# Kernel optimization log

Measured on AMD Instinct MI355X. Metric: run time of the kernel, lower is better.

## Reference

```python
import math
import jax, jax.numpy as jnp
from jax import lax
import numpy as np

D_MODEL = 1024
BATCH = 8
SEQ = 2048
DEPTH = 4
DEC_BATCH = 128
DEC_SEQ = 1
PAST_LEN = 16384

MIX_WIDTH = D_MODEL
HG_WIDTH = 3 * D_MODEL // 8
HG_DK = 64
HG_DV = 64
HG_HEADS = HG_WIDTH // HG_DV
RET_WIDTH = 3 * D_MODEL // 8
RET_DV = 64
RET_HEADS = RET_WIDTH // RET_DV
RET_DK = RET_DV // 2
RET_QK = RET_HEADS * RET_DK
S5_WIDTH = MIX_WIDTH - HG_WIDTH - RET_WIDTH
S5_GROUP = 16
S5_GROUPS = S5_WIDTH // S5_GROUP
S5_STATE = 64
D_FF = 4 * D_MODEL
IN_WIDTH = 4 * HG_WIDTH + 2 * RET_QK + 2 * RET_WIDTH + S5_WIDTH
CHUNK = 16
ROPE_BASE = 10000.0
EPS = 1e-5
ALPHA = (2.0 * DEPTH) ** 0.25
BETA = (8.0 * DEPTH) ** -0.25


def _layer_norm(x, w, b):
    xf = x.astype(jnp.float32)
    mu = jnp.mean(xf, -1, keepdims=True)
    var = jnp.mean(jnp.square(xf - mu), -1, keepdims=True)
    return ((xf - mu) * lax.rsqrt(var + EPS) * w + b).astype(x.dtype)


def _rotary(x, pos):
    half = x.shape[-1] // 2
    inv = ROPE_BASE ** (-jnp.arange(half, dtype=jnp.float32) / half)
    ang = pos[:, None] * inv[None, :]
    cos = jnp.cos(ang)[:, None, :]
    sin = jnp.sin(ang)[:, None, :]
    x1, x2 = x[..., :half], x[..., half:]
    return jnp.concatenate([x1 * cos - x2 * sin, x1 * sin + x2 * cos], axis=-1)


def _chunked_gated_linear(q, k, v, log_f, s0):
    bsz, t, h, _ = q.shape
    dv = v.shape[-1]
    q, k, v, log_f = [a.astype(jnp.float32) for a in (q, k, v, log_f)]
    pad = (-t) % CHUNK
    if pad:
        cfg = ((0, 0), (0, pad), (0, 0), (0, 0))
        q, k, v, log_f = [jnp.pad(a, cfg) for a in (q, k, v, log_f)]
    n = (t + pad) // CHUNK

    def chunks(a):
        return a.reshape(bsz, n, CHUNK, h, a.shape[-1])

    q, k, v, log_f = chunks(q), chunks(k), chunks(v), chunks(log_f)
    b = jnp.cumsum(log_f, axis=2)
    causal = jnp.tril(jnp.ones((CHUNK, CHUNK), dtype=bool))[None, None, :, :, None, None]
    diff = b[:, :, :, None] - b[:, :, None, :]
    rel = jnp.where(causal, jnp.exp(jnp.where(causal, diff, 0.0)), 0.0)
    scores = jnp.einsum('bntshk,bnthk,bnshk->bnhts', rel, q, k)
    o_intra = jnp.einsum('bnhts,bnshv->bnthv', scores, v)
    q_dec = q * jnp.exp(b)
    k_dec = k * jnp.exp(b[:, :, -1:] - b)
    chunk_decay = jnp.exp(b[:, :, -1])

    def step(state, inp):
        qd, kd, vc, cd = inp
        o = jnp.einsum('bthk,bhkv->bthv', qd, state)
        state = cd[..., None] * state + jnp.einsum('bshk,bshv->bhkv', kd, vc)
        return state, o

    xs = tuple(jnp.moveaxis(a, 1, 0) for a in (q_dec, k_dec, v, chunk_decay))
    s_final, o_inter = lax.scan(step, s0.astype(jnp.float32), xs)
    o = o_intra + jnp.moveaxis(o_inter, 0, 1)
    o = o.reshape(bsz, n * CHUNK, h, dv)[:, :t]
    return o, s_final.astype(s0.dtype)


def _s5_combine(e1, e2):
    a1r, a1i, b1r, b1i = e1
    a2r, a2i, b2r, b2i = e2
    return (a2r * a1r - a2i * a1i,
            a2r * a1i + a2i * a1r,
            a2r * b1r - a2i * b1i + b2r,
            a2r * b1i + a2i * b1r + b2i)


def _s5_scan(u, log_dt, a_re, a_im, b_re, b_im, c_re, c_im, d, x0_re, x0_im):
    bsz, t, _ = u.shape
    f32 = jnp.float32
    uf = u.astype(f32).reshape(bsz, t, S5_GROUPS, S5_GROUP)
    a_re, a_im = a_re.astype(f32), a_im.astype(f32)
    dt = jnp.exp(log_dt.astype(f32))[:, None]
    mag = jnp.exp(dt * a_re)
    ab_re = mag * jnp.cos(dt * a_im)
    ab_im = mag * jnp.sin(dt * a_im)
    den = a_re * a_re + a_im * a_im
    nr = ab_re - 1.0
    g_re = (nr * a_re + ab_im * a_im) / den
    g_im = (ab_im * a_re - nr * a_im) / den
    b_re, b_im = b_re.astype(f32), b_im.astype(f32)
    bb_re = g_re[..., None] * b_re - g_im[..., None] * b_im
    bb_im = g_re[..., None] * b_im + g_im[..., None] * b_re
    bu_re = jnp.einsum('btgc,gnc->btgn', uf, bb_re)
    bu_im = jnp.einsum('btgc,gnc->btgn', uf, bb_im)
    x0r, x0i = x0_re.astype(f32), x0_im.astype(f32)
    bu_re = bu_re.at[:, 0].add(ab_re * x0r - ab_im * x0i)
    bu_im = bu_im.at[:, 0].add(ab_re * x0i + ab_im * x0r)
    ar = jnp.broadcast_to(ab_re, bu_re.shape)
    ai = jnp.broadcast_to(ab_im, bu_re.shape)
    _, _, xr, xi = lax.associative_scan(_s5_combine, (ar, ai, bu_re, bu_im), axis=1)
    y = (jnp.einsum('gcn,btgn->btgc', c_re.astype(f32), xr)
         - jnp.einsum('gcn,btgn->btgc', c_im.astype(f32), xi))
    y = y.reshape(bsz, t, S5_WIDTH) + d * uf.reshape(bsz, t, S5_WIDTH)
    return y, xr[:, -1].astype(x0_re.dtype), xi[:, -1].astype(x0_im.dtype)


def _layer(x, pos, s_hg, s_rt, s_re, s_im, w_in, lb, hg_norm_w, ret_norm_w,
           s5_log_dt, s5_a_re, s5_a_im, s5_b_re, s5_b_im, s5_c_re, s5_c_im, s5_d,
           s5_glu_w, s5_glu_b, w_out, ln1_w, ln1_b, w_up, w_down, ln2_w, ln2_b):
    f32 = jnp.float32
    bsz, t, _ = x.shape
    proj = jnp.einsum('btd,de->bte', x, w_in)
    sizes = [HG_WIDTH] * 4 + [RET_QK] * 2 + [RET_WIDTH] * 2 + [S5_WIDTH]
    cuts = [int(c) for c in np.cumsum(sizes)[:-1]]
    hq, hf, hi, hg, rq, rk, rv, rg, su = jnp.split(proj, cuts, axis=-1)

    def heads(a, nh):
        return a.reshape(bsz, t, nh, -1)

    lbf = lb.astype(f32)
    zf = hf.astype(f32)
    f_gate = lbf + (1.0 - lbf) * jax.nn.sigmoid(zf)
    log_f = jnp.log(f_gate)
    k_hg = (1.0 - lbf) * jax.nn.sigmoid(-zf)
    o_hg, s_hg_new = _chunked_gated_linear(heads(jax.nn.silu(hq), HG_HEADS), heads(k_hg, HG_HEADS),
                                           heads(hi, HG_HEADS), heads(log_f, HG_HEADS), s_hg)
    o_hg = o_hg * lax.rsqrt(jnp.mean(jnp.square(o_hg), -1, keepdims=True) + EPS)
    o_hg = o_hg * hg_norm_w * jax.nn.silu(heads(hg, HG_HEADS).astype(f32))
    o_hg = o_hg.reshape(bsz, t, HG_WIDTH)

    q_r = _rotary(heads(rq, RET_HEADS).astype(f32), pos)
    k_r = _rotary(heads(rk, RET_HEADS).astype(f32), pos) * (RET_DK ** -0.5)
    log_gamma = jnp.log1p(-jnp.exp2(-5.0 - jnp.arange(RET_HEADS, dtype=f32)))
    log_f_r = jnp.broadcast_to(log_gamma[:, None], (bsz, t, RET_HEADS, RET_DK))
    o_rt, s_rt_new = _chunked_gated_linear(q_r, k_r, heads(rv, RET_HEADS), log_f_r, s_rt)
    mu = jnp.mean(o_rt, -1, keepdims=True)
    var = jnp.mean(jnp.square(o_rt - mu), -1, keepdims=True)
    o_rt = (o_rt - mu) * lax.rsqrt(var + EPS) * ret_norm_w.reshape(RET_HEADS, RET_DV)
    o_rt = o_rt * jax.nn.silu(heads(rg, RET_HEADS).astype(f32))
    o_rt = o_rt.reshape(bsz, t, RET_WIDTH)

    y5, s_re_new, s_im_new = _s5_scan(su, s5_log_dt, s5_a_re, s5_a_im, s5_b_re, s5_b_im,
                                      s5_c_re, s5_c_im, s5_d, s_re, s_im)
    y5 = jax.nn.gelu(y5)
    y5 = y5 * jax.nn.sigmoid(y5 @ s5_glu_w + s5_glu_b)

    mixed = jnp.concatenate([o_hg, o_rt, y5], axis=-1).astype(x.dtype) @ w_out
    x = _layer_norm(ALPHA * x + mixed, ln1_w, ln1_b)
    ff = jnp.square(jax.nn.relu(x @ w_up)) @ w_down
    x = _layer_norm(ALPHA * x + ff, ln2_w, ln2_b)
    return x, s_hg_new, s_rt_new, s_re_new, s_im_new


def setup_inputs(seed: int = 0) -> dict:
    key = jax.random.key(seed)
    ks = jax.random.split(key, 32)
    f32 = jnp.float32

    def nrm(k, shape, scale):
        return scale * jax.random.normal(k, shape, f32)

    n_idx = jnp.arange(S5_STATE, dtype=f32)
    return {
        "x_prompt": nrm(ks[0], (BATCH, SEQ, D_MODEL), 1.0),
        "x_sample": nrm(ks[1], (DEC_BATCH, DEC_SEQ, D_MODEL), 1.0),
        "state_hgrn": nrm(ks[2], (DEPTH, DEC_BATCH, HG_HEADS, HG_DK, HG_DV), 0.3),
        "state_ret": nrm(ks[3], (DEPTH, DEC_BATCH, RET_HEADS, RET_DK, RET_DV), 1.0),
        "state_s5_re": nrm(ks[4], (DEPTH, DEC_BATCH, S5_GROUPS, S5_STATE), 0.3),
        "state_s5_im": nrm(ks[5], (DEPTH, DEC_BATCH, S5_GROUPS, S5_STATE), 0.3),
        "w_in": nrm(ks[6], (DEPTH, D_MODEL, IN_WIDTH), D_MODEL ** -0.5),
        "hgrn_lb_logits": nrm(ks[7], (DEPTH, HG_WIDTH), 0.1),
        "hgrn_norm_w": 1.0 + nrm(ks[8], (DEPTH, HG_DV), 0.02),
        "ret_norm_w": 1.0 + nrm(ks[9], (DEPTH, RET_WIDTH), 0.02),
        "s5_log_dt": jax.random.uniform(ks[10], (DEPTH, S5_GROUPS), f32, math.log(1e-3), math.log(1e-1)),
        "s5_a_re": -0.5 + nrm(ks[11], (DEPTH, S5_GROUPS, S5_STATE), 0.01),
        "s5_a_im": math.pi * n_idx + nrm(ks[12], (DEPTH, S5_GROUPS, S5_STATE), 0.01),
        "s5_b_re": nrm(ks[13], (DEPTH, S5_GROUPS, S5_STATE, S5_GROUP), (2 * S5_GROUP) ** -0.5),
        "s5_b_im": nrm(ks[14], (DEPTH, S5_GROUPS, S5_STATE, S5_GROUP), (2 * S5_GROUP) ** -0.5),
        "s5_c_re": nrm(ks[15], (DEPTH, S5_GROUPS, S5_GROUP, S5_STATE), (2 * S5_STATE) ** -0.5),
        "s5_c_im": nrm(ks[16], (DEPTH, S5_GROUPS, S5_GROUP, S5_STATE), (2 * S5_STATE) ** -0.5),
        "s5_d": nrm(ks[17], (DEPTH, S5_WIDTH), 0.5),
        "s5_glu_w": nrm(ks[18], (DEPTH, S5_WIDTH, S5_WIDTH), S5_WIDTH ** -0.5),
        "s5_glu_b": nrm(ks[19], (DEPTH, S5_WIDTH), 0.01),
        "w_out": nrm(ks[20], (DEPTH, MIX_WIDTH, D_MODEL), BETA * MIX_WIDTH ** -0.5),
        "ln1_w": 1.0 + nrm(ks[21], (DEPTH, D_MODEL), 0.02),
        "ln1_b": nrm(ks[22], (DEPTH, D_MODEL), 0.02),
        "w_up": nrm(ks[23], (DEPTH, D_MODEL, D_FF), D_MODEL ** -0.5),
        "w_down": nrm(ks[24], (DEPTH, D_FF, D_MODEL), BETA * D_FF ** -0.5),
        "ln2_w": 1.0 + nrm(ks[25], (DEPTH, D_MODEL), 0.02),
        "ln2_b": nrm(ks[26], (DEPTH, D_MODEL), 0.02),
    }


def reference(x_prompt, x_sample, state_hgrn, state_ret, state_s5_re, state_s5_im,
              w_in, hgrn_lb_logits, hgrn_norm_w, ret_norm_w, s5_log_dt, s5_a_re, s5_a_im,
              s5_b_re, s5_b_im, s5_c_re, s5_c_im, s5_d, s5_glu_w, s5_glu_b, w_out,
              ln1_w, ln1_b, w_up, w_down, ln2_w, ln2_b):
    f32 = jnp.float32
    lb_prob = jax.nn.softmax(hgrn_lb_logits.astype(f32), axis=0)
    lower_bounds = jnp.cumsum(lb_prob, axis=0) - lb_prob[0:1]

    bp, tp, _ = x_prompt.shape
    pos_p = jnp.arange(tp, dtype=f32)
    pos_s = PAST_LEN + jnp.arange(x_sample.shape[1], dtype=f32)
    zero_hg = jnp.zeros((bp, HG_HEADS, HG_DK, HG_DV), f32)
    zero_rt = jnp.zeros((bp, RET_HEADS, RET_DK, RET_DV), f32)
    zero_s5 = jnp.zeros((bp, S5_GROUPS, S5_STATE), f32)

    yp, ys = x_prompt, x_sample
    hg_p, rt_p, re_p, im_p = [], [], [], []
    hg_s, rt_s, re_s, im_s = [], [], [], []
# ... rest of the reference not shown
```

## Files before the change

kernel.hip:

```cpp
#include <hip/hip_runtime.h>
#include <hip/hip_cooperative_groups.h>
#include <cstdio>
#include <cstdint>
namespace cg = cooperative_groups;
namespace pg8 {
#define PG8_LAS __attribute__((address_space(3)))
typedef unsigned short bf16_t;
typedef short bf16x8 __attribute__((ext_vector_type(8)));
typedef float f32x4 __attribute__((ext_vector_type(4)));
typedef unsigned u32x4 __attribute__((ext_vector_type(4)));
constexpr int BM = 256, BK = 64, HALF = 128, HTB = HALF * BK * 2  , STAGE_BYTES = 8 * HTB, NXCD = 8, WGM = 8;

__host__ __device__ __forceinline__ int lds_byte(int r, int c) { const int st = (r >> 4) * 2 + (c >> 5), rr = r & 15, cc = c & 31, ob = rr * 64 + cc * 2; return st * 1024 + (ob ^ (((ob >> 9) & 1) << 5)); }
__host__ __device__ __forceinline__ void stage_rc(int b, int& R, int& C) { const int st = b / 1024, sb = b % 1024, swz = sb ^ (((sb >> 9) & 1) << 5); R = (st >> 1) * 16 + swz / 64; C = (st & 1) * 32 + (swz % 64) / 2; }
__host__ __device__ __forceinline__ int perm32(int rho) { const int n = rho >> 4, i = rho & 15; return 8 * (i >> 2) + 4 * n + (i & 3); }

struct Unit { int pm, pn; };
struct Gemm { const bf16_t* A; const bf16_t* Bt; int M, N, K; };

struct StaticOrder {
    int nM, nN, nwg, G, c;
    __host__ __device__ void init(int M, int N, int G_, int c_) { nM = M / BM; nN = N / BM; nwg = nM * nN; G = G_; c = c_; }
    __host__ __device__ bool next(int i, Unit& u) const {
        const long L = (long)i * G + c; if (L >= nwg) return false;
// ... 72 lines not shown
            PG8_LDA(At, 0, 1); PG8_STAGE(PG8_SB(0, 0), b2, voffB); PG8_STAGE(PG8_SB(0, 1), b2 + hstep, voffB); PG8_STAGE(PG8_SA(0, 0), a2, voffA);
            PG8_WAIT_V(8); PG8_WAIT_L(0); PG8_BAR; PG8_MMA(1, 0, At, B0); PG8_MMA(1, 1, At, B1); PG8_BAR; PG8_SCHED;
            PG8_LDB(B0, 1, 0); PG8_LDB(B1, 1, 1); PG8_SCHED; PG8_LDA(At, 1, 0); PG8_STAGE(PG8_SA(0, 1), a2 + hstep, voffA);
            PG8_WAIT_V(8); PG8_WAIT_L(0); PG8_BAR; PG8_MMA(0, 0, At, B0); PG8_MMA(0, 1, At, B1); PG8_BAR; PG8_SCHED;
            PG8_LDA(At, 1, 1); PG8_STAGE(PG8_SB(1, 0), b3, voffB); PG8_STAGE(PG8_SB(1, 1), b3 + hstep, voffB); PG8_STAGE(PG8_SA(1, 0), a3, voffA);
            PG8_WAIT_V(8); PG8_WAIT_L(0); PG8_BAR; PG8_MMA(1, 0, At, B0); PG8_MMA(1, 1, At, B1); PG8_BAR; PG8_SCHED;
            } else {
            PG8_LDB(B0, 0, 0); PG8_SCHED; PG8_LDA(At, 0, 0); PG8_STAGE(PG8_SA(1, 1), a1 + hstep, voffA);
            PG8_WAIT_L(8); PG8_BAR; PG8_WAIT_L(0); PG8_MMA(0, 0, At, B0); PG8_BAR; PG8_SCHED;
            PG8_LDB(B1, 0, 1); PG8_STAGE(PG8_SB(0, 0), b2, voffB);
            PG8_BAR; PG8_WAIT_L(0); PG8_MMA(0, 1, At, B1); PG8_BAR;
            PG8_LDA(At, 0, 1); PG8_STAGE(PG8_SA(0, 0), a2, voffA);
            PG8_BAR; PG8_WAIT_L(0); PG8_MMA(1, 0, At, B0); PG8_BAR; PG8_SCHED;
            PG8_STAGE(PG8_SB(0, 1), b2 + hstep, voffB);
            PG8_WAIT_V(6); PG8_BAR; PG8_MMA(1, 1, At, B1); PG8_BAR;
            PG8_LDB(B0, 1, 0); PG8_SCHED; PG8_LDA(At, 1, 0); PG8_STAGE(PG8_SA(0, 1), a2 + hstep, voffA);
            PG8_WAIT_L(8); PG8_BAR; PG8_WAIT_L(0); PG8_MMA(0, 0, At, B0); PG8_BAR; PG8_SCHED;
            PG8_LDB(B1, 1, 1); PG8_STAGE(PG8_SB(1, 0), b3, voffB);
            PG8_BAR; PG8_WAIT_L(0); PG8_MMA(0, 1, At, B1); PG8_BAR;
            PG8_LDA(At, 1, 1); PG8_STAGE(PG8_SA(1, 0), a3, voffA);
            PG8_BAR; PG8_WAIT_L(0); PG8_MMA(1, 0, At, B0); PG8_BAR; PG8_SCHED;
            PG8_STAGE(PG8_SB(1, 1), b3 + hstep, voffB);
            PG8_WAIT_V(6); PG8_BAR; PG8_MMA(1, 1, At, B1); PG8_BAR;
            }
        }
        if constexpr (ALIGN_EPI) { if (wr == 0) PG8_BAR; }
        if constexpr (!Epi::AFTER_DRAIN) { int l_e; asm volatile("v_mbcnt_lo_u32_b32 %0, -1, 0\n\tv_mbcnt_hi_u32_b32 %0, -1, %0" : "=v"(l_e)); const int fr_e = l_e & 15, fq_e = l_e >> 4;
            E(acc, cur, wr, wc, fr_e, fq_e); S.done(cur); }
        if (!has_next) break;
#pragma unroll
        for (int a = 0; a < 2; ++a)
#pragma unroll
            for (int b = 0; b < 2; ++b)
#pragma unroll
                for (int m = 0; m < 4; ++m)
#pragma unroll
                    for (int n = 0; n < 2; ++n) acc[a][b][m][n] = (f32x4){0.f, 0.f, 0.f, 0.f};
        cur = nxt; cA = nA; cB = nB; ++ui;
        if constexpr (ALIGN_EPI) { if (wr == 1) PG8_BAR; }
    }
    PG8_WAIT_V(0);
    if constexpr (!ALIGN_EPI) { if (wr == 0) PG8_BAR; }
    PG8_BAR;
    if constexpr (Epi::AFTER_DRAIN) { E.fused(acc, cur, wr, wc, fr, fq, lds, wid, lane); S.done(cur); }
#undef PG8_SA
#undef PG8_SB
#undef PG8_STAGE
#undef PG8_LDA
#undef PG8_LDB
#undef PG8_MMA
#undef PG8_WAIT_V
#undef PG8_WAIT_L
#undef PG8_BAR
#undef PG8_SCHED
}
}

#define LAS __attribute__((address_space(3)))
#define DEVI __device__ __forceinline__
typedef unsigned short bf16_t;
typedef short bf16x8 __attribute__((ext_vector_type(8)));
typedef short bf16x4 __attribute__((ext_vector_type(4)));
typedef float f32x4 __attribute__((ext_vector_type(4)));
typedef float f32x2 __attribute__((ext_vector_type(2)));
typedef unsigned u32x4 __attribute__((ext_vector_type(4)));
typedef unsigned u32x2 __attribute__((ext_vector_type(2)));
typedef __bf16 bf16v2 __attribute__((ext_vector_type(2)));
using pg8::Unit;

constexpr int DM = 1024, NP = 16384, NS = 128, MT = NP + NS, SEQ = 2048, NBATCH = 8, DEPTH = 4;
constexpr int INW = 2944, INP = 3072, FF = 4096;
constexpr int C_HQ = 0, C_HF = 384, C_HI = 768, C_HGG = 1152, C_RQ = 1536, C_RK = 1728, C_RV = 1920, C_RG = 2304, C_SU = 2688;
constexpr float LN_EPS = 1e-5f;
constexpr float ALPHA = 1.6817928305074290f;
constexpr int NSEG = 32, SEGL = 64;
constexpr int NU_HG = NBATCH * 6 * NSEG, NU_RT = NBATCH * 6 * NSEG, NU_S5 = NBATCH * 16 * NSEG;

constexpr size_t O_YP = 0, O_YS = 16777216, O_HGP = 16908288, O_RTP = 17694720, O_S5RP = 18087936, O_S5IP = 18120704,
                 O_HGS = 18153472, O_RTS = 30736384, O_S5RS = 37027840, O_S5IS = 37552128;
constexpr size_t MiB = 1u << 20;
constexpr size_t WS_ROPE = 0, WS_LB = 0x48000, WS_APOW = 0x50000, WS_GT = 0xE0000, WS_BB = 0xF0000, WS_CM = 0x130000;
constexpr size_t WS_WIN = 2 * MiB, WS_WOUT = 26 * MiB, WS_WUP = 34 * MiB, WS_WDN = 66 * MiB, WS_WGLU = 98 * MiB;
constexpr size_t WS_XB = 99 * MiB, WS_PROJ = 132 * MiB, WS_MIX = WS_PROJ + (size_t)MT * INP * 2, WS_HID = WS_PROJ;
constexpr size_t WS_Y5 = 262 * MiB, WS_SHG = 271 * MiB, WS_DHG = 295 * MiB, WS_SRT = 296 * MiB, WS_XS5 = 308 * MiB, WS_END = 310 * MiB;
static_assert(WS_MIX + (size_t)MT * DM * 2 <= WS_Y5, "ws map");
constexpr int LDS_BYTES = 147456;

struct Args { const float* in[27]; float* out; unsigned char* ws; };

DEVI float bf2f(bf16_t b) { return __uint_as_float(((unsigned)b) << 16); }
DEVI unsigned pk2(float lo, float hi) { f32x2 v = {lo, hi}; bf16v2 b = __builtin_convertvector(v, bf16v2); return __builtin_bit_cast(unsigned, b); }
DEVI bf16_t f2bf1(float f) { return (bf16_t)(pk2(f, 0.f) & 0xffffu); }
DEVI bf16x4 cvt4(f32x4 v) { u32x2 w; w.x = pk2(v[0], v[1]); w.y = pk2(v[2], v[3]); return __builtin_bit_cast(bf16x4, w); }
DEVI float rcpf(float x) { return __builtin_amdgcn_rcpf(x); }
DEVI float siluf(float x) { return x * rcpf(1.f + __expf(-x)); }
template <int C> DEVI float dpp_f(float x) { return __int_as_float(__builtin_amdgcn_update_dpp(0, __float_as_int(x), C, 0xF, 0xF, false)); }
DEVI float row16_sum(float v) { v += dpp_f<0x128>(v); v += dpp_f<0x124>(v); v += dpp_f<0x122>(v); v += dpp_f<0x121>(v); return v; }
DEVI float rdlane(float v, int l) { return __int_as_float(__builtin_amdgcn_readlane(__float_as_int(v), l)); }
DEVI float wave_sum(float v) { v = row16_sum(v); return (rdlane(v, 0) + rdlane(v, 16)) + (rdlane(v, 32) + rdlane(v, 48)); }
DEVI float bperm(float v, int src) { return __int_as_float(__builtin_amdgcn_ds_bpermute(src << 2, __float_as_int(v))); }
template <int D> DEVI float dpp_shr(float x) { return __int_as_float(__builtin_amdgcn_update_dpp(0, __float_as_int(x), 0x110 + D, 0xF, 0xF, false)); }
#define MFMA16(a, b, c) __builtin_amdgcn_mfma_f32_16x16x16bf16_1k((a), (b), (c), 0, 0, 0)
#define LDSW() asm volatile("s_waitcnt lgkmcnt(0)" ::: "memory")
DEVI int hw_lane() { int l; asm volatile("v_mbcnt_lo_u32_b32 %0, -1, 0\n\tv_mbcnt_hi_u32_b32 %0, -1, %0" : "=v"(l)); return l; }

template <int ACT> struct EpiBf {
    static constexpr bool PERM = true, AFTER_DRAIN = false;
    bf16_t* O; int ldc; int coff; const bf16_t* Y; const float* bias;
    DEVI void apply8(int row, int col, f32x4 v0, f32x4 v1) const {
        if (ACT == 2) {
#pragma unroll
            for (int i = 0; i < 4; ++i) { float a = fmaxf(v0[i], 0.f), b = fmaxf(v1[i], 0.f); v0[i] = a * a; v1[i] = b * b; }
        }
        if (ACT == 3) {
            const u32x4 yw = *(const u32x4*)(Y + (size_t)row * 256 + col);
            const f32x4 b0 = *(const f32x4*)(bias + col), b1 = *(const f32x4*)(bias + col + 4);
#pragma unroll
            for (int i = 0; i < 4; ++i) {
                const unsigned w0 = yw[i >> 1], w1 = yw[2 + (i >> 1)];
                const float y0 = (i & 1) ? __uint_as_float(w0 & 0xffff0000u) : __uint_as_float(w0 << 16);
                const float y1 = (i & 1) ? __uint_as_float(w1 & 0xffff0000u) : __uint_as_float(w1 << 16);
                v0[i] = y0 * rcpf(1.f + __expf(-(v0[i] + b0[i])));
                v1[i] = y1 * rcpf(1.f + __expf(-(v1[i] + b1[i])));
            }
        }
        u32x4 w; w.x = pk2(v0[0], v0[1]); w.y = pk2(v0[2], v0[3]); w.z = pk2(v1[0], v1[1]); w.w = pk2(v1[2], v1[3]);
        *(u32x4*)(O + (size_t)row * ldc + coff + col) = w;
    }
    DEVI void operator()(const f32x4 (&acc)[2][2][4][2], const Unit& u, int wr, int wc, int fr, int fq) const {
        const int row0 = u.pm * 256 + wr * 64 + fr, col0 = u.pn * 256 + wc * 32 + 8 * fq;
#pragma unroll
        for (int ai = 0; ai < 2; ++ai)
#pragma unroll
            for (int m = 0; m < 4; ++m)
#pragma unroll
                for (int bj = 0; bj < 2; ++bj) { apply8(row0 + ai * 128 + m * 16, col0 + bj * 128, acc[ai][bj][m][0], acc[ai][bj][m][1]); if (ACT == 3) asm volatile("" ::: "memory"); }
    }
    DEVI void elem4(int row, int col, f32x4 v) const {
        if (ACT == 2) {
#pragma unroll
            for (int i = 0; i < 4; ++i) { float a = fmaxf(v[i], 0.f); v[i] = a * a; }
        }
        if (ACT == 3) {
            const u32x2 yw = *(const u32x2*)(Y + (size_t)row * 256 + col);
            const f32x4 b0 = *(const f32x4*)(bias + col);
#pragma unroll
            for (int i = 0; i < 4; ++i) {
                const unsigned w0 = yw[i >> 1];
                const float y0 = (i & 1) ? __uint_as_float(w0 & 0xffff0000u) : __uint_as_float(w0 << 16);
                v[i] = y0 * rcpf(1.f + __expf(-(v[i] + b0[i])));
            }
        }
        u32x2 w; w.x = pk2(v[0], v[1]); w.y = pk2(v[2], v[3]);
        *(u32x2*)(O + (size_t)row * ldc + coff + col) = w;
    }
};
struct EpiRes {
    static constexpr bool PERM = false, AFTER_DRAIN = false;
    const float* base; float* out; const float* sbase; float* sout;
    DEVI void operator()(const f32x4 (&acc)[2][2][4][2], const Unit& u, int wr, int wc, int fr, int fq) const {
        const int row0 = u.pm * 256 + wr * 64 + fr, col0 = u.pn * 256 + wc * 32 + 4 * fq;
#pragma unroll
        for (int ai = 0; ai < 2; ++ai)
#pragma unroll
            for (int m = 0; m < 4; ++m) {
                const size_t ro = (size_t)(row0 + ai * 128 + m * 16) * DM;
#pragma unroll
                for (int bj = 0; bj < 2; ++bj)
#pragma unroll
                    for (int n = 0; n < 2; ++n) {
                        const size_t o = ro + col0 + bj * 128 + n * 16;
                        const f32x4 b = *(const f32x4*)(base + o);
                        *(f32x4*)(out + o) = b * ALPHA + acc[ai][bj][m][n];
                    }
                asm volatile("" ::: "memory");
            }
    }
    DEVI void elem4(int row, int col, f32x4 v) const {
        const size_t o = (size_t)(row - NP) * DM + col;
        const f32x4 b = *(const f32x4*)(sbase + o);
        *(f32x4*)(sout + o) = b * ALPHA + v;
    }
};

template <class Epi> DEVI void sample_gemm(const bf16_t* A, const bf16_t* Bt, int N, int K, const Epi& E, int wave, int bx, int Gp) {
    const int lane = hw_lane();
    const int fr = lane & 15, fq = lane >> 4;
// ... 390 lines not shown
    for (int i = gt; i < 48 * 4096; i += ngt) {
        const int bh = i >> 12, e = i & 4095, k = e >> 6; float run = 0.f;
#pragma unroll 8
        for (int s = 0; s < NSEG; ++s) { const size_t u = (size_t)bh * NSEG + s; const float sl = SHG[u * 4096 + e], d = DHG[u * 64 + k]; SHG[u * 4096 + e] = run; run = d * run + sl; }
        a.out[O_HGP + ((size_t)layer * 48 + bh) * 4096 + e] = run;
    }
    for (int i = gt; i < 48 * 2048; i += ngt) {
        const int bh = i >> 11, e = i & 2047, h = bh % 6; float run = 0.f;
        const float d = __expf(64.f * log1pf(-exp2f(-5.f - (float)h)));
#pragma unroll 8
        for (int s = 0; s < NSEG; ++s) { const size_t u = (size_t)bh * NSEG + s; const float sl = SRT[u * 2048 + e]; SRT[u * 2048 + e] = run; run = d * run + sl; }
        a.out[O_RTP + ((size_t)layer * 48 + bh) * 2048 + e] = run;
    }
    for (int i = gt; i < 128 * 64; i += ngt) {
        const int bg = i >> 6, n = i & 63, g = bg & 15; const f32x2 a64 = APOW[(size_t)((layer * 16 + g) * 17 + 16) * 64 + n];
        float rr = 0.f, ri = 0.f;
#pragma unroll 8
        for (int s = 0; s < NSEG; ++s) { float* p = XS5 + ((size_t)bg * NSEG + s) * 128; const float lr = p[n], li = p[64 + n]; p[n] = rr; p[64 + n] = ri;
            const float nr = a64[0] * rr - a64[1] * ri + lr, ni = a64[0] * ri + a64[1] * rr + li; rr = nr; ri = ni; }
        a.out[O_S5RP + ((size_t)layer * 128 + bg) * 64 + n] = rr; a.out[O_S5IP + ((size_t)layer * 128 + bg) * 64 + n] = ri;
    }
    const bf16_t* PROJ = (const bf16_t*)(ws + WS_PROJ); bf16_t* MIX = (bf16_t*)(ws + WS_MIX); bf16_t* Y5 = (bf16_t*)(ws + WS_Y5);
    const f32x2* ROPE = (const f32x2*)(ws + WS_ROPE);
    for (int u = gw; u < 768 + 768 + 2048; u += ngw) {
        if (u < 768) {
            const int b = u / 6, h = u % 6; const bf16_t* pr = PROJ + (size_t)(NP + b) * INP;
            const float lb = ((const float*)(ws + WS_LB))[layer * 384 + h * 64 + lane], oml = 1.f - lb;
            float z = bf2f(pr[C_HF + h * 64 + lane]); z = fminf(fmaxf(z, -30.f), 30.f);
            const float e = __expf(-z), sg = rcpf(1.f + e), fk = lb + oml * sg, kk = oml * e * sg, qk = siluf(bf2f(pr[C_HQ + h * 64 + lane]));
            const float vv = bf2f(pr[C_HI + h * 64 + lane]);
            const float* s0 = a.in[2] + (((size_t)layer * 128 + b) * 6 + h) * 4096; float* s1 = a.out + O_HGS + (((size_t)layer * 128 + b) * 6 + h) * 4096;
            float o = 0.f;
#pragma unroll 8
            for (int k = 0; k < 64; ++k) { const float f = rdlane(fk, k), kv = rdlane(kk, k), q = rdlane(qk, k); const float s = f * s0[k * 64 + lane] + kv * vv; s1[k * 64 + lane] = s; o += q * s; }
            const float ss = wave_sum(o * o) * (1.f / 64.f);
            const float gte = siluf(bf2f(pr[C_HGG + h * 64 + lane]));
            MIX[(size_t)(NP + b) * DM + h * 64 + lane] = f2bf1(o * rsqrtf(ss + LN_EPS) * a.in[8][layer * 64 + lane] * gte);
        } else if (u < 1536) {
            const int v_ = u - 768, b = v_ / 6, h = v_ % 6; const bf16_t* pr = PROJ + (size_t)(NP + b) * INP;
            const float gam = 1.f - exp2f(-5.f - (float)h);
            const int kl = lane & 31, i = kl & 15; const bool lo = kl < 16; const f32x2 cs = ROPE[2048 * 16 + i];
            const float xk = bf2f(pr[C_RK + h * 32 + kl]), xkp = bf2f(pr[C_RK + h * 32 + (kl ^ 16)]);
            const float xq = bf2f(pr[C_RQ + h * 32 + kl]), xqp = bf2f(pr[C_RQ + h * 32 + (kl ^ 16)]);
            const float kk = (lo ? xk * cs[0] - xkp * cs[1] : xkp * cs[1] + xk * cs[0]) * 0.17677669529663687f;
            const float qk = lo ? xq * cs[0] - xqp * cs[1] : xqp * cs[1] + xq * cs[0];
            const float vv = bf2f(pr[C_RV + h * 64 + lane]);
            const float* s0 = a.in[3] + (((size_t)layer * 128 + b) * 6 + h) * 2048; float* s1 = a.out + O_RTS + (((size_t)layer * 128 + b) * 6 + h) * 2048;
            float o = 0.f;
#pragma unroll 8
            for (int k = 0; k < 32; ++k) { const float kv = rdlane(kk, k), q = rdlane(qk, k); const float s = gam * s0[k * 64 + lane] + kv * vv; s1[k * 64 + lane] = s; o += q * s; }
            const float mu = wave_sum(o) * (1.f / 64.f), d = o - mu, var = wave_sum(d * d) * (1.f / 64.f);
            const float gte = siluf(bf2f(pr[C_RG + h * 64 + lane]));
            MIX[(size_t)(NP + b) * DM + 384 + h * 64 + lane] = f2bf1(d * rsqrtf(var + LN_EPS) * a.in[9][layer * 384 + h * 64 + lane] * gte);
        } else {
            const int v_ = u - 1536, b = v_ >> 4, g = v_ & 15, lgi = layer * 16 + g; const bf16_t* pr = PROJ + (size_t)(NP + b) * INP;
            const f32x2 gt_ = ((const f32x2*)(ws + WS_GT))[lgi * 64 + lane], ab = APOW[(size_t)(lgi * 17) * 64 + lane];
            const float* bre = a.in[13] + ((size_t)lgi * 64 + lane) * 16; const float* bim = a.in[14] + ((size_t)lgi * 64 + lane) * 16;
            float uu[16], bur = 0.f, bui = 0.f;
#pragma unroll
            for (int c = 0; c < 16; ++c) { uu[c] = bf2f(pr[C_SU + g * 16 + c]); const float br = bre[c], bi = bim[c]; bur += (gt_[0] * br - gt_[1] * bi) * uu[c]; bui += (gt_[0] * bi + gt_[1] * br) * uu[c]; }
            const size_t so = (((size_t)layer * 128 + b) * 16 + g) * 64 + lane;
            const float x0r = a.in[4][so], x0i = a.in[5][so];
            const float x1r = ab[0] * x0r - ab[1] * x0i + bur, x1i = ab[0] * x0i + ab[1] * x0r + bui;
            a.out[O_S5RS + so] = x1r; a.out[O_S5IS + so] = x1i;
            float ymine = 0.f;
#pragma unroll
            for (int c = 0; c < 16; ++c) {
                const float cr = a.in[15][((size_t)lgi * 16 + c) * 64 + lane], ci = a.in[16][((size_t)lgi * 16 + c) * 64 + lane];
                const float y = wave_sum(cr * x1r - ci * x1i) + a.in[17][layer * 256 + g * 16 + c] * uu[c];
                if (lane == c) ymine = y;
            }
            if (lane < 16) { const float x = ymine; Y5[(size_t)(NP + b) * 256 + g * 16 + lane] = f2bf1(x * rcpf(1.f + __expf(-1.5957691216057308f * (x + 0.044715f * x * x * x)))); }
        }
    }
}

__global__ void __launch_bounds__(512, 2) fwd_megakernel(Args args) {
    extern __shared__ __attribute__((aligned(16))) unsigned char lds_raw[];
    cg::grid_group grid = cg::this_grid();
    LAS unsigned char* lds = (LAS unsigned char*)lds_raw;
    const int wave = __builtin_amdgcn_readfirstlane((int)threadIdx.x >> 6); const int lane = 0;
    const int G = gridDim.x, gw = blockIdx.x * 8 + wave, ngw = G * 8;
    unsigned char* const ws0 = args.ws;

#ifndef NO_PRO
    prologue(args, lds, wave, lane, gw, ngw);
#endif
    grid.sync();

    for (int l = 0; l < DEPTH; ++l) {
#define LP() int lp = l; asm volatile("" : "+s"(lp)); int wv = wave; asm volatile("" : "+s"(wv)); int bx = blockIdx.x; asm volatile("" : "+s"(bx)); int Gp = G; asm volatile("" : "+s"(Gp)); unsigned char* ws = ws0; asm volatile("" : "+s"(ws)); \
    bf16_t* XB = (bf16_t*)(ws + WS_XB); bf16_t* PROJ = (bf16_t*)(ws + WS_PROJ); bf16_t* MIX = (bf16_t*)(ws + WS_MIX); bf16_t* HID = (bf16_t*)(ws + WS_HID); bf16_t* Y5 = (bf16_t*)(ws + WS_Y5); (void)XB; (void)PROJ; (void)MIX; (void)HID; (void)Y5
        {
            LP(); const bf16_t* WIN = (const bf16_t*)(ws + WS_WIN) + (size_t)lp * INP * DM;
            pg8::Gemm g{XB, WIN, NP, INP, DM}; pg8::StaticOrder S; S.init(NP, INP, Gp, bx);
            EpiBf<0> E{PROJ, INP, 0, nullptr, nullptr};
#ifndef NO_GEMM
            pg8::gemm_phase<EpiBf<0>, pg8::StaticOrder, true, true>(lds, g, S, E, wv);
#endif
#ifndef NO_SG
            sample_gemm(XB, WIN, INW, DM, E, wv, bx, Gp);
#endif
        }
        grid.sync();
        { LP(); mixer_pass<false>(args, ws, lds, wv, lane, bx * 8 + wv, Gp * 8, lp); }
        grid.sync();

#ifndef NO_PB
        { LP(); mixer_pass_b(args, ws, wv, lane, bx * 8 + wv, Gp * 8, lp); }
#endif

        grid.sync();
        { LP(); mixer_pass<true>(args, ws, lds, wv, lane, bx * 8 + wv, Gp * 8, lp); }
        grid.sync();
        {
            LP(); const bf16_t* WGLU = (const bf16_t*)(ws + WS_WGLU) + (size_t)lp * 256 * 256;
            pg8::Gemm g{Y5, WGLU, NP, 256, 256}; pg8::StaticOrder S; S.init(NP, 256, Gp, bx);
            EpiBf<3> E{MIX, DM, 768, Y5, args.in[19] + lp * 256};
#ifndef NO_GEMM
            pg8::gemm_phase<EpiBf<3>, pg8::StaticOrder, true, true>(lds, g, S, E, wv);
#endif
#ifndef NO_SG
            sample_gemm(Y5, WGLU, 256, 256, E, wv, bx, Gp);
#endif
        }
        grid.sync();
        {
            LP(); const bf16_t* WOUT = (const bf16_t*)(ws + WS_WOUT) + (size_t)lp * DM * DM;
            pg8::Gemm g{MIX, WOUT, NP, DM, DM}; pg8::StaticOrder S; S.init(NP, DM, Gp, bx);
            EpiRes E{lp == 0 ? args.in[0] : args.out, args.out, lp == 0 ? args.in[1] : args.out + O_YS, args.out + O_YS};
#ifndef NO_GEMM
            pg8::gemm_phase<EpiRes, pg8::StaticOrder, true, true>(lds, g, S, E, wv);
#endif
#ifndef NO_SG
            sample_gemm(MIX, WOUT, DM, DM, E, wv, bx, Gp);
#endif
        }
        grid.sync();
        { LP(); ln_phase(args.out, args.in[21] + lp * DM, args.in[22] + lp * DM, XB, lane, bx * 8 + wv, Gp * 8); }
        grid.sync();
        {
            LP(); const bf16_t* WUP = (const bf16_t*)(ws + WS_WUP) + (size_t)lp * FF * DM;
            pg8::Gemm g{XB, WUP, NP, FF, DM}; pg8::StaticOrder S; S.init(NP, FF, Gp, bx);
            EpiBf<2> E{HID, FF, 0, nullptr, nullptr};
#ifndef NO_GEMM
            pg8::gemm_phase<EpiBf<2>, pg8::StaticOrder, true, true>(lds, g, S, E, wv);
#endif
#ifndef NO_SG
            sample_gemm(XB, WUP, FF, DM, E, wv, bx, Gp);
#endif
        }
        grid.sync();
        {
            LP(); const bf16_t* WDN = (const bf16_t*)(ws + WS_WDN) + (size_t)lp * DM * FF;
            pg8::Gemm g{HID, WDN, NP, DM, FF}; pg8::StaticOrder S; S.init(NP, DM, Gp, bx);
            EpiRes E{args.out, args.out, args.out + O_YS, args.out + O_YS};
#ifndef NO_GEMM
            pg8::gemm_phase<EpiRes, pg8::StaticOrder, true, true>(lds, g, S, E, wv);
#endif
#ifndef NO_SG
            sample_gemm(HID, WDN, DM, FF, E, wv, bx, Gp);
#endif
        }
        grid.sync();
        { LP(); ln_phase(args.out, args.in[25] + lp * DM, args.in[26] + lp * DM, XB, lane, bx * 8 + wv, Gp * 8); }
        if (l + 1 < DEPTH) grid.sync();
#undef LP
    }
}

extern "C" void kernel_launch(void* const* d_in, const int* in_sizes, int n_in, void* d_out, int out_size, void* d_ws, size_t ws_size, hipStream_t stream) {
    static int grid = 0;
    if (grid == 0) {
        int dev = 0, cus = 0, per_cu = 0;
        hipGetDevice(&dev);
        hipDeviceGetAttribute(&cus, hipDeviceAttributeMultiprocessorCount, dev);
        hipFuncSetAttribute((const void*)fwd_megakernel, hipFuncAttributeMaxDynamicSharedMemorySize, LDS_BYTES);
        hipOccupancyMaxActiveBlocksPerMultiprocessor(&per_cu, (const void*)fwd_megakernel, 512, LDS_BYTES);
        if (per_cu < 1) { fprintf(stderr, "kernel_launch: occupancy query says %d blocks per CU\n", per_cu); per_cu = 1; }
        (void)hipGetLastError();
        grid = cus;
        if (n_in != 27 || ws_size < WS_END) fprintf(stderr, "kernel_launch: unexpected n_in %d / ws_size %zu\n", n_in, ws_size);
    }
    Args a{};
    for (int i = 0; i < 27; ++i) a.in[i] = (const float*)d_in[i];
    a.out = (float*)d_out; a.ws = (unsigned char*)d_ws;
    void* kargs[] = {&a};
    hipError_t e = hipLaunchCooperativeKernel((const void*)fwd_megakernel, dim3(grid), dim3(512), kargs, LDS_BYTES, stream);
    if (e != hipSuccess) fprintf(stderr, "cooperative launch failed: %s (grid %d)\n", hipGetErrorString(e), grid);
}
```

Measured before the change: 4.181 ms.

## Replace cooperative grid.sync with hierarchical per-XCD atomic barrier

Replaces the cooperative-groups grid.sync between phases with a custom two-level barrier. Blocks first arrive on a per-XCD counter, then one leader per XCD arrives on a top-level counter, so most of the spinning stays within an XCD. Control words live in a new workspace region that a hipMemsetAsync clears before each launch. The barrier adds a timeout escape path and extra memset work, and its correctness depends on the fence and atomic ordering being right.

```diff
diff --git a/kernel.hip b/kernel.hip
--- a/kernel.hip
+++ b/kernel.hip
@@ -178,7 +178,8 @@
 constexpr size_t WS_ROPE = 0, WS_LB = 0x48000, WS_APOW = 0x50000, WS_GT = 0xE0000, WS_BB = 0xF0000, WS_CM = 0x130000;
 constexpr size_t WS_WIN = 2 * MiB, WS_WOUT = 26 * MiB, WS_WUP = 34 * MiB, WS_WDN = 66 * MiB, WS_WGLU = 98 * MiB;
 constexpr size_t WS_XB = 99 * MiB, WS_PROJ = 132 * MiB, WS_MIX = WS_PROJ + (size_t)MT * INP * 2, WS_HID = WS_PROJ;
-constexpr size_t WS_Y5 = 262 * MiB, WS_SHG = 271 * MiB, WS_DHG = 295 * MiB, WS_SRT = 296 * MiB, WS_XS5 = 308 * MiB, WS_END = 310 * MiB;
+constexpr size_t WS_Y5 = 262 * MiB, WS_SHG = 271 * MiB, WS_DHG = 295 * MiB, WS_SRT = 296 * MiB, WS_XS5 = 308 * MiB, WS_CTL = 310 * MiB, WS_END = 311 * MiB;
+constexpr size_t CTL_ZERO_BYTES = 16384;
 static_assert(WS_MIX + (size_t)MT * DM * 2 <= WS_Y5, "ws map");
 constexpr int LDS_BYTES = 147456;
 
@@ -199,6 +200,75 @@
 #define MFMA16(a, b, c) __builtin_amdgcn_mfma_f32_16x16x16bf16_1k((a), (b), (c), 0, 0, 0)
 #define LDSW() asm volatile("s_waitcnt lgkmcnt(0)" ::: "memory")
 DEVI int hw_lane() { int l; asm volatile("v_mbcnt_lo_u32_b32 %0, -1, 0\n\tv_mbcnt_hi_u32_b32 %0, -1, %0" : "=v"(l)); return l; }
+
+#define XB_TMO      128
+#define XB_XCNT(j)  (256  + 64 * (j))
+#define XB_XSUB(j)  (1280 + 64 * (j))
+#define XB_XGEN(j)  (2304 + 64 * (j))
+#define XB_TOP      3328
+#define XB_TOPGEN   3392
+#define XCD_BAR_WORDS 3456
+#define XB_SPIN_CAP (1u << 18)
+
+__device__ __forceinline__ unsigned xb_ld(unsigned* p)              { return __hip_atomic_load(p, __ATOMIC_RELAXED, __HIP_MEMORY_SCOPE_AGENT); }
+__device__ __forceinline__ unsigned xb_add(unsigned* p, unsigned v) { return __hip_atomic_fetch_add(p, v, __ATOMIC_RELAXED, __HIP_MEMORY_SCOPE_AGENT); }
+__device__ __forceinline__ unsigned xb_xcc_id() { return (unsigned)__builtin_amdgcn_s_getreg((3 << 11) | 20) & 0xFu; }
+#define XB_SPIN(cond, bar) do { unsigned _sp = 0; while (cond) { __builtin_amdgcn_s_sleep(1); \
+    if ((++_sp & 255u) == 0u) { if (xb_ld(&(bar)[XB_TMO])) break; if (_sp > XB_SPIN_CAP) { atomicAdd(&(bar)[XB_TMO], 1u); break; } } } } while (0)
+
+struct XcdBarrier {
+    unsigned* bar; unsigned x;
+    volatile LAS unsigned* st;
+};
+
+__device__ __forceinline__ XcdBarrier xcd_barrier_post(unsigned* bar, volatile LAS unsigned* st, bool leader) {
+    XcdBarrier b; b.bar = bar; b.x = xb_xcc_id(); b.st = st;
+    if (leader) (void)xb_add(&bar[XB_XCNT(b.x)], 1u);
+    return b;
+}
+__device__ __forceinline__ void xcd_barrier_complete(unsigned* bar, unsigned x, unsigned& nloc, unsigned& nx) {
+    const unsigned G = gridDim.x * gridDim.y * gridDim.z;
+    unsigned sum, cnt, mine, sp = 0u;
+    for (;;) {
+        sum = 0u; cnt = 0u; mine = 0u;
+#pragma unroll
+        for (unsigned j = 0; j < 16; ++j) { const unsigned c = xb_ld(&bar[XB_XCNT(j)]); sum += c; cnt += (c > 0u) ? 1u : 0u; mine = (j == x) ? c : mine; }
+        if (sum == G) break;
+        __builtin_amdgcn_s_sleep(1);
+        if ((++sp & 255u) == 0u) { if (xb_ld(&bar[XB_TMO])) break; if (sp > XB_SPIN_CAP) { atomicAdd(&bar[XB_TMO], 1u); break; } }
+    }
+    nloc = mine > 0u ? mine : 1u; nx = cnt > 0u ? cnt : 1u;
+}
+
+__device__ __forceinline__ void xcd_barrier(const XcdBarrier& b, int wave_) {
+    asm volatile("s_waitcnt vmcnt(0)" ::: "memory");
+    __syncthreads();
+    if (wave_ == 0 && hw_lane() == 0) {
+        unsigned* bar = b.bar;
+        __builtin_amdgcn_s_waitcnt(0);
+        unsigned nloc = b.st[0], nx = b.st[1];
+        if (nloc == 0u) { xcd_barrier_complete(bar, b.x, nloc, nx); b.st[0] = nloc; b.st[1] = nx; }
+        const unsigned old = xb_add(&bar[XB_XSUB(b.x)], 1u);
+        const unsigned gen = old / nloc;
+        if (old + 1u == (gen + 1u) * nloc) {
+            __builtin_amdgcn_fence(__ATOMIC_RELEASE, "agent");
+            asm volatile("s_waitcnt vmcnt(0)" ::: "memory");
+            const unsigned og = xb_add(&bar[XB_TOP], 1u);
+            const unsigned tg = og / nx;
+            if (og + 1u == (tg + 1u) * nx) xb_add(&bar[XB_TOPGEN], 1u);
+            else XB_SPIN(xb_ld(&bar[XB_TOPGEN]) == tg, bar);
+            __builtin_amdgcn_fence(__ATOMIC_ACQUIRE, "agent");
+            xb_add(&bar[XB_XGEN(b.x)], 1u);
+            asm volatile("s_waitcnt vmcnt(0)" ::: "memory");
+        } else {
+            XB_SPIN(xb_ld(&bar[XB_XGEN(b.x)]) == gen, bar);
+            __builtin_amdgcn_fence(__ATOMIC_ACQUIRE, "agent");
+            asm volatile("s_waitcnt vmcnt(0)" ::: "memory");
+        }
+    }
+    __syncthreads();
+}
+
 
 template <int ACT> struct EpiBf {
     static constexpr bool PERM = true, AFTER_DRAIN = false;
@@ -755,6 +825,11 @@
     const int wave = __builtin_amdgcn_readfirstlane((int)threadIdx.x >> 6); const int lane = 0;
     const int G = gridDim.x, gw = blockIdx.x * 8 + wave, ngw = G * 8;
     unsigned char* const ws0 = args.ws;
+    LAS unsigned* bst = (LAS unsigned*)(lds + 131072);
+    if (threadIdx.x == 0) { bst[0] = 0u; bst[1] = 0u; }
+    __syncthreads();
+    const XcdBarrier xbar = xcd_barrier_post((unsigned*)(ws0 + WS_CTL), (volatile LAS unsigned*)bst, threadIdx.x == 0);
+#define GSYNC() xcd_barrier(xbar, wave)
 
 #ifndef NO_PRO
     prologue(args, lds, wave, lane, gw, ngw);
@@ -775,17 +850,17 @@
             sample_gemm(XB, WIN, INW, DM, E, wv, bx, Gp);
 #endif
         }
-        grid.sync();
+        GSYNC();
         { LP(); mixer_pass<false>(args, ws, lds, wv, lane, bx * 8 + wv, Gp * 8, lp); }
-        grid.sync();
+        GSYNC();
 
 #ifndef NO_PB
         { LP(); mixer_pass_b(args, ws, wv, lane, bx * 8 + wv, Gp * 8, lp); }
 #endif
 
-        grid.sync();
+        GSYNC();
         { LP(); mixer_pass<true>(args, ws, lds, wv, lane, bx * 8 + wv, Gp * 8, lp); }
-        grid.sync();
+        GSYNC();
         {
             LP(); const bf16_t* WGLU = (const bf16_t*)(ws + WS_WGLU) + (size_t)lp * 256 * 256;
             pg8::Gemm g{Y5, WGLU, NP, 256, 256}; pg8::StaticOrder S; S.init(NP, 256, Gp, bx);
@@ -797,7 +872,7 @@
             sample_gemm(Y5, WGLU, 256, 256, E, wv, bx, Gp);
 #endif
         }
-        grid.sync();
+        GSYNC();
         {
             LP(); const bf16_t* WOUT = (const bf16_t*)(ws + WS_WOUT) + (size_t)lp * DM * DM;
             pg8::Gemm g{MIX, WOUT, NP, DM, DM}; pg8::StaticOrder S; S.init(NP, DM, Gp, bx);
@@ -809,9 +884,9 @@
             sample_gemm(MIX, WOUT, DM, DM, E, wv, bx, Gp);
 #endif
         }
-        grid.sync();
+        GSYNC();
         { LP(); ln_phase(args.out, args.in[21] + lp * DM, args.in[22] + lp * DM, XB, lane, bx * 8 + wv, Gp * 8); }
-        grid.sync();
+        GSYNC();
         {
             LP(); const bf16_t* WUP = (const bf16_t*)(ws + WS_WUP) + (size_t)lp * FF * DM;
             pg8::Gemm g{XB, WUP, NP, FF, DM}; pg8::StaticOrder S; S.init(NP, FF, Gp, bx);
@@ -823,7 +898,7 @@
             sample_gemm(XB, WUP, FF, DM, E, wv, bx, Gp);
 #endif
         }
-        grid.sync();
+        GSYNC();
         {
             LP(); const bf16_t* WDN = (const bf16_t*)(ws + WS_WDN) + (size_t)lp * DM * FF;
             pg8::Gemm g{HID, WDN, NP, DM, FF}; pg8::StaticOrder S; S.init(NP, DM, Gp, bx);
@@ -835,9 +910,9 @@
             sample_gemm(HID, WDN, DM, FF, E, wv, bx, Gp);
 #endif
         }
-        grid.sync();
+        GSYNC();
         { LP(); ln_phase(args.out, args.in[25] + lp * DM, args.in[26] + lp * DM, XB, lane, bx * 8 + wv, Gp * 8); }
-        if (l + 1 < DEPTH) grid.sync();
+        if (l + 1 < DEPTH) GSYNC();
 #undef LP
     }
 }
@@ -855,6 +930,7 @@
         grid = cus;
         if (n_in != 27 || ws_size < WS_END) fprintf(stderr, "kernel_launch: unexpected n_in %d / ws_size %zu\n", n_in, ws_size);
     }
+    (void)hipMemsetAsync((unsigned char*)d_ws + WS_CTL, 0, CTL_ZERO_BYTES, stream);
     Args a{};
     for (int i = 0; i < 27; ++i) a.in[i] = (const float*)d_in[i];
     a.out = (float*)d_out; a.ws = (unsigned char*)d_ws;
```

Result: faster. 3.387 ms (-19.0%).
